# Kernel optimization log

Measured on AMD Instinct MI355X. Metric: run time of the kernel, lower is better.

The kernel has to match this reference:

```python
import jax, jax.numpy as jnp
from jax import lax

D_MODEL = 1024
BATCH = 32
SEQ = 256
DEPTH = 2
DEC_BATCH = 8
DEC_SEQ = 1024
PAST_LEN = 256

GRID_W = 64
Q_BLOCK = 128
CHUNK = 128
HEAD_DIM = 64
ATTN_W = D_MODEL // 2
N_HEADS = ATTN_W // HEAD_DIM
N_KV_HEADS = N_HEADS // 4
KV_W = N_KV_HEADS * HEAD_DIM
LRU_W = D_MODEL // 4
LRU_BLOCKS = 4
LRU_BW = LRU_W // LRU_BLOCKS
CONV_W = 4
RG_C = 8.0
MLP_W = D_MODEL // 4
MLP_GROUPS = 4
MLP_GW = MLP_W // MLP_GROUPS
MIX_W = ATTN_W + LRU_W + MLP_W
IN_W = ATTN_W + 2 * KV_W + 2 * LRU_W + 2 * MLP_W
SPLITS = (ATTN_W, ATTN_W + KV_W, ATTN_W + 2 * KV_W,
          ATTN_W + 2 * KV_W + LRU_W, ATTN_W + 2 * KV_W + 2 * LRU_W)
D_FF = 4 * D_MODEL
ROPE_THETA = 10000.0
ALPHA = (2 * DEPTH) ** 0.25
BETA = (8 * DEPTH) ** -0.25
EPS = 1e-6


def _layernorm(x, g, b):
    xf = x.astype(jnp.float32)
    mu = jnp.mean(xf, -1, keepdims=True)
    var = jnp.mean(jnp.square(xf - mu), -1, keepdims=True)
    return ((xf - mu) * lax.rsqrt(var + EPS) * g + b).astype(x.dtype)


def _rmsnorm(x, g):
    xf = x.astype(jnp.float32)
    return (xf * lax.rsqrt(jnp.mean(xf * xf, -1, keepdims=True) + EPS) * g).astype(x.dtype)


def _axial_rope(x):
    L = x.shape[1]
    rows = L // GRID_W
    pos_row = jnp.repeat(jnp.arange(rows), GRID_W).astype(jnp.float32)
    pos_col = jnp.tile(jnp.arange(GRID_W), rows).astype(jnp.float32)
    n_f = HEAD_DIM // 4
    inv = ROPE_THETA ** (-jnp.arange(n_f, dtype=jnp.float32) / n_f)
    ang = jnp.concatenate([pos_row[:, None] * inv, pos_col[:, None] * inv], -1)
    cos = jnp.cos(ang)[None, :, None, :]
    sin = jnp.sin(ang)[None, :, None, :]
    x1 = x[..., 0::2].astype(jnp.float32)
    x2 = x[..., 1::2].astype(jnp.float32)
    o = jnp.stack([x1 * cos - x2 * sin, x1 * sin + x2 * cos], -1)
    return o.reshape(x.shape).astype(x.dtype)


def _block_attention(q, k, v):
    B, Lq = q.shape[:2]
    G = N_HEADS // N_KV_HEADS
    nb = Lq // Q_BLOCK
    qb = q.reshape(B, nb, Q_BLOCK, N_KV_HEADS, G, HEAD_DIM).transpose(1, 0, 2, 3, 4, 5)
    scale = HEAD_DIM ** -0.5

    def one_block(qblk):
        s = jnp.einsum('bqkgd,btkd->bkgqt', qblk, k).astype(jnp.float32) * scale
        p = jax.nn.softmax(s, axis=-1).astype(v.dtype)
        return jnp.einsum('bkgqt,btkd->bqkgd', p, v)

    o = lax.map(one_block, qb)
    return o.transpose(1, 0, 2, 3, 4, 5).reshape(B, Lq, ATTN_W)


def _dwconv(x, w, b):
    L = x.shape[1]
    left = (CONV_W - 1) // 2
    right = CONV_W - 1 - left
    xp = jnp.pad(x, ((0, 0), (left, right), (0, 0)))
    return sum(xp[:, j:j + L] * w[j] for j in range(CONV_W)) + b


def _rglru_dir(x, wa, ba, wx, bx, lam, h0):
    B, L, _ = x.shape
    xb = x.reshape(B, L, LRU_BLOCKS, LRU_BW)
    r = jax.nn.sigmoid((jnp.einsum('blnc,ncd->blnd', xb, wa).reshape(B, L, LRU_W) + ba).astype(jnp.float32))
    i = jax.nn.sigmoid((jnp.einsum('blnc,ncd->blnd', xb, wx).reshape(B, L, LRU_W) + bx).astype(jnp.float32))
    log_a = -RG_C * jax.nn.softplus(-lam.astype(jnp.float32)) * r
    a = jnp.exp(log_a)
    u = jnp.sqrt(-jnp.expm1(2.0 * log_a)) * i * x.astype(jnp.float32)

    def combine(e1, e2):
        a1, b1 = e1
        a2, b2 = e2
        return a1 * a2, a2 * b1 + b2

    A, Bc = lax.associative_scan(combine, (a, u), axis=1)
    h = A * h0.astype(jnp.float32)[:, None, :] + Bc
    return h, h[:, -1]


def _rglru_bidir(x, lp, h0):
    hf, sf = _rglru_dir(x, lp['wa'][0], lp['ba'][0], lp['wx'][0], lp['bx'][0], lp['lam'][0], h0[:, 0])
    hb, sb = _rglru_dir(jnp.flip(x, 1), lp['wa'][1], lp['ba'][1], lp['wx'][1], lp['bx'][1],
                        lp['lam'][1], h0[:, 1])
    y = (hf + jnp.flip(hb, 1)).astype(x.dtype)
    return y, jnp.stack([sf, sb], 1).astype(x.dtype)


def _chunk_gmlp(zm, lp):
    z = jax.nn.gelu(zm)
    u, v = z[..., :MLP_W], z[..., MLP_W:]
    v = _layernorm(v, lp['mlp_g'], lp['mlp_b'])
    B, L, _ = v.shape
    vb = v.reshape(B, L // CHUNK, CHUNK, MLP_GROUPS, MLP_GW)
    s = jnp.einsum('gpq,bnqgc->bnpgc', lp['ws'], vb) + lp['bs'].T[None, None, :, :, None]
    return u * s.reshape(B, L, MLP_W)


def _mixer(h, lp, ctx):
    B, L, _ = h.shape
    z = h @ lp['w_in']
    q, k, v, xr, gr, zm = jnp.split(z, SPLITS, axis=-1)
    q = _rmsnorm(q.reshape(B, L, N_HEADS, HEAD_DIM), lp['q_g'])
    k = _rmsnorm(k.reshape(B, L, N_KV_HEADS, HEAD_DIM), lp['k_g'])
    v = v.reshape(B, L, N_KV_HEADS, HEAD_DIM)
    if ctx is None:
        attn = _block_attention(q, k, v)
        h0 = jnp.zeros((B, 2, LRU_W), h.dtype)
    else:
        ck, cv, cs = ctx
        keys = jnp.concatenate([ck, _axial_rope(k)], axis=1)
        vals = jnp.concatenate([cv, v], axis=1)
        attn = _block_attention(_axial_rope(q), keys, vals)
        h0 = cs
    xc = _dwconv(xr, lp['conv_w'], lp['conv_b'])
    y_lru, s_fin = _rglru_bidir(xc, lp, h0)
    y_lru = y_lru * jax.nn.gelu(gr)
    y_mlp = _chunk_gmlp(zm, lp)
    out = jnp.concatenate([attn, y_lru, y_mlp], axis=-1) @ lp['w_out']
    return out, k, v, s_fin


def _layer(x, mod, lp, ctx):
    sh1, sc1, g1, sh2, sc2, g2 = jnp.split(mod, 6, axis=-1)
    out, k, v, s = _mixer(x * (1 + sc1) + sh1, lp, ctx)
    x = _layernorm(ALPHA * x + g1 * out, lp['ln1_g'], lp['ln1_b'])
    hff = x * (1 + sc2) + sh2
    f = jnp.square(jax.nn.relu(hff @ lp['w_ff1'] + lp['b_ff1'])) @ lp['w_ff2'] + lp['b_ff2']
    x = _layernorm(ALPHA * x + g2 * f, lp['ln2_g'], lp['ln2_b'])
    return x, k, v, s


def setup_inputs(seed: int = 0) -> dict:
    key = jax.random.key(seed)
    ks = jax.random.split(key, 40)
    nrm = lambda i, shape, s: jax.random.normal(ks[i], shape, jnp.float32) * s
    a8 = jax.random.uniform(ks[20], (DEPTH, 2, LRU_W), jnp.float32, 0.9, 0.999)
    sig = a8 ** (1.0 / RG_C)
    lam = jnp.log(sig) - jnp.log1p(-sig)
    return {
        "x_prompt": nrm(0, (BATCH, SEQ, D_MODEL), 1.0),
        "x_sample": nrm(1, (DEC_BATCH, DEC_SEQ, D_MODEL), 1.0),
        "c": nrm(2, (DEC_BATCH, D_MODEL), 1.0),
        "cache_k": nrm(3, (DEC_BATCH, DEPTH, PAST_LEN, N_KV_HEADS, HEAD_DIM), 1.0),
        "cache_v": nrm(4, (DEC_BATCH, DEPTH, PAST_LEN, N_KV_HEADS, HEAD_DIM), 1.0),
        "state_lru": nrm(5, (DEC_BATCH, DEPTH, 2, LRU_W), 0.5),
        "c_ctx": nrm(6, (D_MODEL,), 1.0),
        "w_ada": nrm(7, (DEPTH, D_MODEL, 6 * D_MODEL), 0.5 * D_MODEL ** -0.5),
        "b_ada": nrm(8, (DEPTH, 6 * D_MODEL), 0.02),
        "w_in": nrm(9, (DEPTH, D_MODEL, IN_W), D_MODEL ** -0.5),
        "q_norm_g": 1.0 + nrm(10, (DEPTH, HEAD_DIM), 0.02),
        "k_norm_g": 1.0 + nrm(11, (DEPTH, HEAD_DIM), 0.02),
        "conv_w": nrm(12, (DEPTH, CONV_W, LRU_W), CONV_W ** -0.5),
        "conv_b": nrm(13, (DEPTH, LRU_W), 0.02),
        "lru_wa": nrm(14, (DEPTH, 2, LRU_BLOCKS, LRU_BW, LRU_BW), LRU_BW ** -0.5),
        "lru_ba": nrm(15, (DEPTH, 2, LRU_W), 0.02),
        "lru_wx": nrm(16, (DEPTH, 2, LRU_BLOCKS, LRU_BW, LRU_BW), LRU_BW ** -0.5),
        "lru_bx": nrm(17, (DEPTH, 2, LRU_W), 0.02),
        "lru_lam": lam,
        "mlp_norm_g": 1.0 + nrm(18, (DEPTH, MLP_W), 0.02),
        "mlp_norm_b": nrm(19, (DEPTH, MLP_W), 0.02),
        "mlp_ws": nrm(21, (DEPTH, MLP_GROUPS, CHUNK, CHUNK), 0.5 * CHUNK ** -0.5),
        "mlp_bs": 1.0 + nrm(22, (DEPTH, MLP_GROUPS, CHUNK), 0.02),
        "w_out": nrm(23, (DEPTH, MIX_W, D_MODEL), BETA * MIX_W ** -0.5),
        "ln1_g": 1.0 + nrm(24, (DEPTH, D_MODEL), 0.02),
        "ln1_b": nrm(25, (DEPTH, D_MODEL), 0.02),
        "w_ff1": nrm(26, (DEPTH, D_MODEL, D_FF), D_MODEL ** -0.5),
        "b_ff1": nrm(27, (DEPTH, D_FF), 0.02),
        "w_ff2": nrm(28, (DEPTH, D_FF, D_MODEL), BETA * D_FF ** -0.5),
        "b_ff2": nrm(29, (DEPTH, D_MODEL), 0.02),
        "ln2_g": 1.0 + nrm(30, (DEPTH, D_MODEL), 0.02),
        "ln2_b": nrm(31, (DEPTH, D_MODEL), 0.02),
    }


def reference(x_prompt, x_sample, c, cache_k, cache_v, state_lru, c_ctx, w_ada, b_ada, w_in,
              q_norm_g, k_norm_g, conv_w, conv_b, lru_wa, lru_ba, lru_wx, lru_bx, lru_lam,
              mlp_norm_g, mlp_norm_b, mlp_ws, mlp_bs, w_out, ln1_g, ln1_b, w_ff1, b_ff1,
              w_ff2, b_ff2, ln2_g, ln2_b):
    y_prompt = x_prompt
    y_sample = x_sample
    new_k, new_v, new_s = [], [], []
    for l in range(DEPTH):
        lp = dict(w_in=w_in[l], q_g=q_norm_g[l], k_g=k_norm_g[l], conv_w=conv_w[l], conv_b=conv_b[l],
                  wa=lru_wa[l], ba=lru_ba[l], wx=lru_wx[l], bx=lru_bx[l], lam=lru_lam[l],
                  mlp_g=mlp_norm_g[l], mlp_b=mlp_norm_b[l], ws=mlp_ws[l], bs=mlp_bs[l],
                  w_out=w_out[l], ln1_g=ln1_g[l], ln1_b=ln1_b[l], w_ff1=w_ff1[l], b_ff1=b_ff1[l],
                  w_ff2=w_ff2[l], b_ff2=b_ff2[l], ln2_g=ln2_g[l], ln2_b=ln2_b[l])
        mod_ctx = (jax.nn.silu(c_ctx) @ w_ada[l] + b_ada[l])[None, None, :]
        mod_lat = (jax.nn.silu(c) @ w_ada[l] + b_ada[l])[:, None, :]
        y_prompt, k_l, v_l, s_l = _layer(y_prompt, mod_ctx, lp, None)
        new_k.append(k_l)
        new_v.append(v_l)
        new_s.append(s_l)
        y_sample, _, _, _ = _layer(y_sample, mod_lat, lp,
                                   (cache_k[:, l], cache_v[:, l], state_lru[:, l]))
    new_cache_k = jnp.stack(new_k, axis=1)
    new_cache_v = jnp.stack(new_v, axis=1)
    new_state_lru = jnp.stack(new_s, axis=1)
    return (y_prompt, y_sample, new_cache_k, new_cache_v, new_state_lru)
```

## Files before the change

### kernel.hip

```cpp
#include <hip/hip_runtime.h>
#include <hip/hip_cooperative_groups.h>
#include <cstdio>
#include <cstdint>
namespace cg = cooperative_groups;

#ifndef MULTI_LAUNCH
#define MULTI_LAUNCH 0
#endif

typedef unsigned short bf16_t;
using bf16x8 = __attribute__((ext_vector_type(8))) short;
using f32x4 = __attribute__((ext_vector_type(4))) float;
#define DEV __device__ __forceinline__
#define VTID ((int)(threadIdx.x & 255))
#define VBID ((int)(blockIdx.x * 2 + (threadIdx.x >> 8)))
#define VNB ((int)(gridDim.x * 2))

constexpr int MT = 16384;
constexpr int NPHASE = 18;
constexpr size_t OFF_YK = 16777216, OFF_YV = OFF_YK + 2097152, OFF_ST = OFF_YV + 2097152;
constexpr float ALPHA = 1.41421356237f;
constexpr float QSCALE = 0.125f * 1.4426950408889634f;
constexpr int SMEM_BYTES = 131072;

struct Params {
  const float *x_prompt, *x_sample, *c, *cache_k, *cache_v, *state_lru, *c_ctx, *w_ada, *b_ada, *w_in,
      *q_g, *k_g, *conv_w, *conv_b, *lru_wa, *lru_ba, *lru_wx, *lru_bx, *lru_lam, *mlp_g, *mlp_b, *mlp_ws, *mlp_bs,
      *w_out, *ln1_g, *ln1_b, *w_ff1, *b_ff1, *w_ff2, *b_ff2, *ln2_g, *ln2_b;
  float* out;
  bf16_t *wt_in, *wt_out, *wt_ff1, *wt_ff2, *wt_lru;
  float *mod, *rope, *cdec;
  bf16_t *abuf;
  bf16_t *zf;
  float *au;
  bf16_t *kb_lat, *vt_lat;
  bf16_t *kb_ctx, *vt_ctx;
  unsigned *bar;
  float *rstat;
};

union U8 { uint4 u; bf16x8 v; bf16_t h[8]; unsigned w[4]; };

DEV float bf2f(bf16_t h) { return __uint_as_float(((unsigned)h) << 16); }
DEV bf16_t f2bf(float f) { unsigned u = __float_as_uint(f); u += 0x7fffu + ((u >> 16) & 1u); return (bf16_t)(u >> 16); }
DEV unsigned pack2(float a, float b) { unsigned r; asm volatile("v_cvt_pk_bf16_f32 %0, %1, %2" : "=v"(r) : "v"(a), "v"(b)); return r; }
DEV float gelu_t(float x) { float y = 0.7978845608028654f * (x + 0.044715f * x * x * x); float t = 1.f - 2.f * __builtin_amdgcn_rcpf(1.f + __expf(2.f * y)); return 0.5f * x * (1.f + t); }
DEV float sigmoidf_(float x) { return __builtin_amdgcn_rcpf(1.f + __expf(-x)); }
DEV int own_row(int x, int r) { return r < 1024 ? (x << 10) + r : 8192 + (x << 10) + (r - 1024); }
DEV int own_panel(int vp) { const int x = vp >> 3, lp = vp & 7; return lp < 4 ? 4 * x + lp : 32 + 4 * x + (lp - 4); }
DEV int xrow(int vm) { const int k = vm >> 11, c = (vm & 2047) >> 3, w = vm & 7; return own_row(c & 7, (k << 8) + ((c >> 3) << 3) + w); }
DEV int cond_of(int m) { return m < 8192 ? 0 : 1 + ((m - 8192) >> 10); }
DEV f32x4 mfma16(bf16x8 a, bf16x8 b, f32x4 c) { return __builtin_amdgcn_mfma_f32_16x16x32_bf16(a, b, c, 0, 0, 0); }
DEV float wave_sum(float v) {
#pragma unroll
  for (int o = 32; o >= 1; o >>= 1) v += __shfl_xor(v, o);
  return v;
}

DEV void transpose_tile(const float* __restrict__ src, bf16_t* __restrict__ dst, int lds_, int ldd, char* smem) {
  float* T = (float*)smem;
  const int tid = VTID;
#pragma unroll
  for (int i = 0; i < 4; ++i) {
    int k = (tid >> 4) + 16 * i, n4 = (tid & 15) * 4;
    float4 v = *(const float4*)(src + (size_t)k * lds_ + n4);
    T[k * 65 + n4 + 0] = v.x; T[k * 65 + n4 + 1] = v.y; T[k * 65 + n4 + 2] = v.z; T[k * 65 + n4 + 3] = v.w;
  }
  __syncthreads();
#pragma unroll
  for (int i = 0; i < 2; ++i) {
    int n = (tid >> 3) + 32 * i, k8 = (tid & 7) * 8;
    U8 o;
#pragma unroll
    for (int j = 0; j < 4; ++j) o.w[j] = pack2(T[(k8 + 2 * j) * 65 + n], T[(k8 + 2 * j + 1) * 65 + n]);
    *(uint4*)(dst + (size_t)n * ldd + k8) = o.u;
  }
  __syncthreads();
}
DEV void transpose_w(const float* __restrict__ W, bf16_t* __restrict__ Wt, int K, int N, int tk, int tn, char* smem) {
  transpose_tile(W + (size_t)(tk * 64) * N + tn * 64, Wt + (size_t)(tn * 64) * K + tk * 64, N, K, smem);
}

DEV void tr_desc(const Params& p, int t, const float*& src, int& lds_, bf16_t*& dst, int& ldd) {
  if (t < 2 * 2768) {
    const int l = t / 2768, r = t % 2768;
    const float* W; bf16_t* Wt; int K, N, tk, tn;
    if (r < 448) { W = p.w_in + (size_t)l * 1024 * 1792; Wt = p.wt_in + (size_t)l * 1792 * 1024; K = 1024; N = 1792; tk = r / 28; tn = r % 28; }
    else if (r < 704) { const int i = r - 448; W = p.w_out + (size_t)l * 1024 * 1024; Wt = p.wt_out + (size_t)l * 1024 * 1024; K = 1024; N = 1024; tk = i / 16; tn = i % 16; }
    else if (r < 1728) { const int i = r - 704; W = p.w_ff1 + (size_t)l * 1024 * 4096; Wt = p.wt_ff1 + (size_t)l * 4096 * 1024; K = 1024; N = 4096; tk = i / 64; tn = i % 64; }
    else if (r < 2752) { const int i = r - 1728; W = p.w_ff2 + (size_t)l * 4096 * 1024; Wt = p.wt_ff2 + (size_t)l * 1024 * 4096; K = 4096; N = 1024; tk = i / 16; tn = i % 16; }
    else {
      const int idx = r - 2752, dir = idx >> 3, blk = (idx >> 1) & 3, mat = idx & 1;
      src = (mat == 0 ? p.lru_wa : p.lru_wx) + (size_t)(((l * 2 + dir) * 4 + blk)) * 4096; lds_ = 64;
      dst = p.wt_lru + (size_t)((((l * 2 + dir) * 4 + blk) * 2 + mat)) * 4096; ldd = 64; return;
    }
    src = W + (size_t)(tk * 64) * N + tn * 64; lds_ = N; dst = Wt + (size_t)(tn * 64) * K + tk * 64; ldd = K;
  } else {
    const int j = t - 2 * 2768, tt = j & 3, kvh = (j >> 2) & 1, l = (j >> 3) & 1, b = j >> 4;
    src = p.cache_v + ((size_t)(b * 2 + l) * 256 + tt * 64) * 128 + kvh * 64; lds_ = 128;
    dst = p.vt_lat + ((size_t)((l * 8 + b) * 2 + kvh) * 64) * 1280 + tt * 64; ldd = 1280;
  }
}

DEV void transpose_all(const Params& p, char* smem) {
  constexpr int NTR = 2 * 2768 + 128;
  float* T = (float*)smem;
  const int tid = VTID, kr = tid >> 4, n4 = (tid & 15) * 4;
  int t = VBID;
  if (t >= NTR) return;
  const float* src; bf16_t* dst; int lds_, ldd;
  tr_desc(p, t, src, lds_, dst, ldd);
  float4 cur[4];
#pragma unroll
  for (int i = 0; i < 4; ++i) cur[i] = *(const float4*)(src + (size_t)(kr + 16 * i) * lds_ + n4);
  while (t < NTR) {
    const int tn = t + VNB;
    const float* nsrc = src; bf16_t* ndst = dst; int nlds = lds_, nldd = ldd;
    float4 nxt[4];
    if (tn < NTR) {
      tr_desc(p, tn, nsrc, nlds, ndst, nldd);
#pragma unroll
      for (int i = 0; i < 4; ++i) nxt[i] = *(const float4*)(nsrc + (size_t)(kr + 16 * i) * nlds + n4);
    }
#pragma unroll
    for (int i = 0; i < 4; ++i) {
      const int k = kr + 16 * i;
      T[k * 65 + n4 + 0] = cur[i].x; T[k * 65 + n4 + 1] = cur[i].y; T[k * 65 + n4 + 2] = cur[i].z; T[k * 65 + n4 + 3] = cur[i].w;
    }
    __syncthreads();
#pragma unroll
    for (int i = 0; i < 2; ++i) {
      const int n = (tid >> 3) + 32 * i, k8 = (tid & 7) * 8;
      U8 o;
#pragma unroll
      for (int j = 0; j < 4; ++j) o.w[j] = pack2(T[(k8 + 2 * j) * 65 + n], T[(k8 + 2 * j + 1) * 65 + n]);
      *(uint4*)(dst + (size_t)n * ldd + k8) = o.u;
    }
    __syncthreads();
    if (tn < NTR) {
#pragma unroll
      for (int i = 0; i < 4; ++i) cur[i] = nxt[i];
    }
    src = nsrc; dst = ndst; lds_ = nlds; ldd = nldd; t = tn;
  }
}

DEV void phase0(const Params& p, char* smem) {
  const int tid = VTID;
  const int NT0 = 192 - 128, NITEMS = 192 + 64 + 2;
  for (int it = VBID; it < NITEMS; it += VNB) {
    if (it < 192) {
      const int l = it / 96, n0 = (it % 96) * 64;
      float* s = (float*)smem;
      float* red = s + 9 * 1024;
      for (int idx = tid; idx < 9 * 1024; idx += 256) {
        int c = idx >> 10, k = idx & 1023;
        float v = (c == 0) ? p.c_ctx[k] : p.c[(c - 1) * 1024 + k];
        s[idx] = v / (1.f + __expf(-v));
      }
      __syncthreads();
      const int w = tid >> 6, lane = tid & 63, cq = lane & 15, ks = lane >> 4;
      const int kbase = (w * 4 + ks) * 64;
      float acc[9][4];
#pragma unroll
      for (int c = 0; c < 9; ++c) { acc[c][0] = 0.f; acc[c][1] = 0.f; acc[c][2] = 0.f; acc[c][3] = 0.f; }
      const float* wp = p.w_ada + ((size_t)l * 1024 + kbase) * 6144 + n0 + cq * 4;
      for (int kb = 0; kb < 64; kb += 16) {
        float4 wv[16];
#pragma unroll
        for (int j = 0; j < 16; ++j) wv[j] = *(const float4*)(wp + (size_t)(kb + j) * 6144);
#pragma unroll
        for (int j = 0; j < 16; ++j)
#pragma unroll
          for (int c = 0; c < 9; ++c) {
            const float sv = s[c * 1024 + kbase + kb + j];
            acc[c][0] += sv * wv[j].x; acc[c][1] += sv * wv[j].y; acc[c][2] += sv * wv[j].z; acc[c][3] += sv * wv[j].w;
          }
      }
#pragma unroll
      for (int c = 0; c < 9; ++c)
#pragma unroll
        for (int e = 0; e < 4; ++e) {
          float a = acc[c][e];
          a += __shfl_xor(a, 16); a += __shfl_xor(a, 32);
          if (ks == 0) red[(w * 9 + c) * 64 + cq * 4 + e] = a;
        }
      __syncthreads();
      for (int idx = tid; idx < 576; idx += 256) {
        int c = idx >> 6, nn = idx & 63;
        float v = red[(0 * 9 + c) * 64 + nn] + red[(1 * 9 + c) * 64 + nn] + red[(2 * 9 + c) * 64 + nn] + red[(3 * 9 + c) * 64 + nn] +
                  p.b_ada[l * 6144 + n0 + nn];
        p.mod[((size_t)l * 9 + c) * 6144 + n0 + nn] = v;
      }
      __syncthreads();
    } else if (it >= NT0 + 128 && it < NT0 + 192) {
      const int j = it - NT0 - 128;
#pragma unroll
      for (int i = 0; i < 4; ++i) {
        const int e = (j * 1024 + i * 256 + tid) * 8;
        const int d = e & 63, kvh = (e >> 6) & 1, t = (e >> 7) & 255, l = (e >> 15) & 1, b = e >> 16;
        const float4 a0 = *(const float4*)(p.cache_k + e), a1 = *(const float4*)(p.cache_k + e + 4);
        U8 o; o.w[0] = pack2(a0.x, a0.y); o.w[1] = pack2(a0.z, a0.w); o.w[2] = pack2(a1.x, a1.y); o.w[3] = pack2(a1.z, a1.w);
        *(uint4*)(p.kb_lat + ((size_t)((l * 8 + b) * 2 + kvh) * 1280 + t) * 64 + d) = o.u;
      }
    } else if (it >= NT0 + 192) {
      if (it == NT0 + 192)
      for (int idx = tid; idx < 1024; idx += 256) {
        int pp = idx >> 4, f = idx & 15;
        float inv = powf(10000.f, -(float)f / 16.f);
        float ang = (float)pp * inv;
        float nrev = rintf(ang * 0.15915494309189535f);
        float r = fmaf(-nrev, 6.28125f, ang);
        r = fmaf(-nrev, 0.0019353071795864769f, r);
        p.rope[idx * 2 + 0] = __cosf(r);
        p.rope[idx * 2 + 1] = __sinf(r);
      }
      if (it == NT0 + 192)
      for (int idx = tid; idx < 1024; idx += 256) {
        const float xn = -p.lru_lam[idx];
        p.cdec[idx] = -8.f * (fmaxf(xn, 0.f) + log1pf(expf(-fabsf(xn))));
      }
    }
  }
  transpose_all(p, smem);
}

DEV void ln_mod_phase(const Params& p, int l, int mode) {
  const int lane = threadIdx.x & 63, w = threadIdx.x >> 6;
  const float* lg = nullptr; const float* lb = nullptr;
  if (mode == 1) { lg = p.ln2_g + (l - 1) * 1024; lb = p.ln2_b + (l - 1) * 1024; }
  else if (mode == 2) { lg = p.ln1_g + l * 1024; lb = p.ln1_b + l * 1024; }
  else if (mode == 3) { lg = p.ln2_g + l * 1024; lb = p.ln2_b + l * 1024; }
  const int shoff = (mode == 2) ? 3072 : 0;
  const int mstride = gridDim.x * 8;
  float4 nv[4];
  {
    const int m = xrow(blockIdx.x * 8 + w);
    const float* src = (mode == 0) ? ((m < 8192) ? p.x_prompt + (size_t)m * 1024 : p.x_sample + (size_t)(m - 8192) * 1024) : p.out + (size_t)m * 1024;
#pragma unroll
    for (int i = 0; i < 4; ++i) nv[i] = *(const float4*)(src + i * 256 + lane * 4);
  }
  for (int vm = blockIdx.x * 8 + w; vm < MT; vm += mstride) {
    const int m = xrow(vm);
    float4 v[4];
#pragma unroll
    for (int i = 0; i < 4; ++i) v[i] = nv[i];
    {
      const int mn = xrow((vm + mstride < MT) ? vm + mstride : vm);
      const float* src = (mode == 0) ? ((mn < 8192) ? p.x_prompt + (size_t)mn * 1024 : p.x_sample + (size_t)(mn - 8192) * 1024) : p.out + (size_t)mn * 1024;
#pragma unroll
      for (int i = 0; i < 4; ++i) nv[i] = *(const float4*)(src + i * 256 + lane * 4);
    }
    if (mode != 0) {
      float s = 0.f;
#pragma unroll
      for (int i = 0; i < 4; ++i) s += v[i].x + v[i].y + v[i].z + v[i].w;
      const float mean = wave_sum(s) * (1.f / 1024.f);
      float s2 = 0.f;
#pragma unroll
      for (int i = 0; i < 4; ++i) { float a = v[i].x - mean, b = v[i].y - mean, c = v[i].z - mean, d = v[i].w - mean; s2 += a * a + b * b + c * c + d * d; }
      const float rstd = rsqrtf(wave_sum(s2) * (1.f / 1024.f) + 1e-6f);
#pragma unroll
      for (int i = 0; i < 4; ++i) {
        float4 g = *(const float4*)(lg + i * 256 + lane * 4), b = *(const float4*)(lb + i * 256 + lane * 4);
        v[i].x = (v[i].x - mean) * rstd * g.x + b.x; v[i].y = (v[i].y - mean) * rstd * g.y + b.y;
        v[i].z = (v[i].z - mean) * rstd * g.z + b.z; v[i].w = (v[i].w - mean) * rstd * g.w + b.w;
        if (mode == 3) *(float4*)(p.out + (size_t)m * 1024 + i * 256 + lane * 4) = v[i];
      }
      if (mode != 3 && lane == 0) *(float2*)(p.rstat + (size_t)m * 2) = make_float2(mean, rstd);
    }
    if (mode != 3) {
      const float* md = p.mod + ((size_t)l * 9 + cond_of(m)) * 6144 + shoff;
#pragma unroll
      for (int i = 0; i < 4; ++i) {
        float4 sh = *(const float4*)(md + i * 256 + lane * 4), sc = *(const float4*)(md + 1024 + i * 256 + lane * 4);
        uint2 o;
        o.x = pack2(v[i].x * (1.f + sc.x) + sh.x, v[i].y * (1.f + sc.y) + sh.y);
        o.y = pack2(v[i].z * (1.f + sc.z) + sh.z, v[i].w * (1.f + sc.w) + sh.w);
        *(uint2*)(p.abuf + (size_t)m * 1024 + i * 256 + lane * 4) = o;
      }
    }
  }
}

#define LAS3 __attribute__((address_space(3)))
namespace g8 {
constexpr int BM = 256, BK = 64, HALF = 128, HTB = HALF * BK * 2, NXCD = 8, WGM = 4;
DEV int lds_byte(int r, int c) { const int st = (r >> 4) * 2 + (c >> 5), rr = r & 15, cc = c & 31, ob = rr * 64 + cc * 2; return st * 1024 + (ob ^ (((ob >> 9) & 1) << 5)); }
DEV void stage_rc(int b, int& R, int& C) { const int st = b / 1024, sb = b % 1024, swz = sb ^ (((sb >> 9) & 1) << 5); R = (st >> 1) * 16 + swz / 64; C = (st & 1) * 32 + (swz % 64) / 2; }
DEV bool unit_of(int i, int nM, int nN, int& pm, int& pn) {
  const int nwg = nM * nN;
  const long L = (long)i * gridDim.x + blockIdx.x; if (L >= nwg) return false;
  int wgid = (int)L; { const int q = nwg / NXCD, r = nwg % NXCD, xcd = wgid % NXCD, off = wgid / NXCD; wgid = (xcd < r ? xcd * (q + 1) : r * (q + 1) + (xcd - r) * q) + off; }
  const int nig = WGM * nN, gid = wgid / nig, fm = gid * WGM, gsz = (nM - fm) < WGM ? (nM - fm) : WGM;
  pm = own_panel(fm + ((wgid % nig) % gsz)); pn = (wgid % nig) / gsz; return true;
}
}

template <int EPI>
DEV void gemm_epilogue(const Params& p, int l, f32x4 (&acc)[2][2][4][2], int pm, int pn, int wr, int wc, int fr, int fq) {
  const int brow = pm * 256, bcol = pn * 256;
  const float* md = p.mod + ((size_t)l * 9 + cond_of(brow)) * 6144;
#pragma unroll
  for (int bj = 0; bj < 2; ++bj)
#pragma unroll
    for (int n = 0; n < 2; ++n) {
      const int col = bcol + bj * 128 + wc * 32 + n * 16 + fq * 4;
      float4 gate = make_float4(0.f, 0.f, 0.f, 0.f), bias = make_float4(0.f, 0.f, 0.f, 0.f);
      if (EPI == 2) gate = *(const float4*)(md + 2048 + col);
      if (EPI == 3) bias = *(const float4*)(p.b_ff1 + l * 4096 + col);
      if (EPI == 4) { gate = *(const float4*)(md + 5120 + col); bias = *(const float4*)(p.b_ff2 + l * 1024 + col); }
#pragma unroll
      for (int ai = 0; ai < 2; ++ai)
#pragma unroll
        for (int m = 0; m < 4; ++m) {
          const int row = brow + ai * 128 + wr * 64 + m * 16 + fr;
          const f32x4 v = acc[ai][bj][m][n];
          if (EPI == 1) {
            uint2 o; o.x = pack2(v[0], v[1]); o.y = pack2(v[2], v[3]);
            *(uint2*)(p.zf + (size_t)row * 1792 + col) = o;
          } else if (EPI == 2) {
            const float* xs = (l == 0) ? ((row < 8192) ? p.x_prompt + (size_t)row * 1024 : p.x_sample + (size_t)(row - 8192) * 1024) : p.out + (size_t)row * 1024;
            const float4 x = *(const float4*)(xs + col);
            *(float4*)(p.out + (size_t)row * 1024 + col) = make_float4(ALPHA * x.x + gate.x * v[0], ALPHA * x.y + gate.y * v[1], ALPHA * x.z + gate.z * v[2], ALPHA * x.w + gate.w * v[3]);
          } else if (EPI == 3) {
            const float t0 = fmaxf(v[0] + bias.x, 0.f), t1 = fmaxf(v[1] + bias.y, 0.f), t2 = fmaxf(v[2] + bias.z, 0.f), t3 = fmaxf(v[3] + bias.w, 0.f);
            uint2 o; o.x = pack2(t0 * t0, t1 * t1); o.y = pack2(t2 * t2, t3 * t3);
            *(uint2*)(p.zf + (size_t)row * 4096 + col) = o;
          } else {
            float* xo = p.out + (size_t)row * 1024 + col;
            const float4 x = *(const float4*)xo;
            *(float4*)xo = make_float4(ALPHA * x.x + gate.x * (v[0] + bias.x), ALPHA * x.y + gate.y * (v[1] + bias.y), ALPHA * x.z + gate.z * (v[2] + bias.z), ALPHA * x.w + gate.w * (v[3] + bias.w));
          }
        }
    }
}

template <int EPI>
DEV void gemm_epilogue_lnres(const Params& p, int l, f32x4 (&acc)[2][2][4][2], int pm, int pn, int wr, int wc, int fr, int fq) {
  const int brow = pm * 256, bcol = pn * 256;
  const float* md = p.mod + ((size_t)l * 9 + cond_of(brow)) * 6144;
  float mean[2][4], rstd[2][4];
  {
    const unsigned so = (unsigned)(brow + wr * 64 + fr) * 2u;
#pragma unroll
    for (int ai = 0; ai < 2; ++ai)
#pragma unroll
      for (int m = 0; m < 4; ++m) { const float2 t = *(const float2*)(p.rstat + (so + (unsigned)((ai * 128 + m * 16) * 2))); mean[ai][m] = t.x; rstd[ai][m] = t.y; }
  }
  const float* lg = (EPI == 2) ? p.ln2_g + (l - 1) * 1024 : p.ln1_g + l * 1024;
  const float* lb = (EPI == 2) ? p.ln2_b + (l - 1) * 1024 : p.ln1_b + l * 1024;
  const unsigned co = (unsigned)(bcol + wc * 32 + fq * 4);
  const unsigned ro = (unsigned)(brow + wr * 64 + fr) * 1024u + co;
#pragma unroll
  for (int bj = 0; bj < 2; ++bj)
#pragma unroll
    for (int n = 0; n < 2; ++n) {
      unsigned col = co + (unsigned)(bj * 128 + n * 16), rb = ro + (unsigned)(bj * 128 + n * 16);
      asm volatile("" : "+v"(col), "+v"(rb));
      float4 gate, bias = make_float4(0.f, 0.f, 0.f, 0.f);
      if (EPI == 2) gate = *(const float4*)(md + 2048 + col);
      else { gate = *(const float4*)(md + 5120 + col); bias = *(const float4*)(p.b_ff2 + l * 1024 + col); }
      const float4 g4 = *(const float4*)(lg + col), b4 = *(const float4*)(lb + col);
#pragma unroll
      for (int ai = 0; ai < 2; ++ai)
#pragma unroll
        for (int m = 0; m < 4; ++m) {
          float* xo = p.out + (rb + (unsigned)((ai * 128 + m * 16) * 1024));
          const float4 x = *(const float4*)xo;
          const float mu = mean[ai][m], rr = rstd[ai][m];
          const f32x4 v = acc[ai][bj][m][n];
          const float x0 = (x.x - mu) * rr * g4.x + b4.x, x1 = (x.y - mu) * rr * g4.y + b4.y, x2 = (x.z - mu) * rr * g4.z + b4.z, x3 = (x.w - mu) * rr * g4.w + b4.w;
          *(float4*)xo = make_float4(ALPHA * x0 + gate.x * (v[0] + bias.x), ALPHA * x1 + gate.y * (v[1] + bias.y), ALPHA * x2 + gate.z * (v[2] + bias.z), ALPHA * x3 + gate.w * (v[3] + bias.w));
        }
    }
}

// ... 511 lines not shown
      *(uint2*)(p.abuf + m * 1024 + 768 + g * 64 + c) = o;
    }
  }
  __syncthreads();
}

DEV void lru_apply_item(const Params& p, int l, int ti2) {
  const int C = VTID;
  const int ti = ti2 >> 1, th = (ti2 & 1) * 32;
  const int m0 = ti * 64;
  int ms, L, b; bool lat = m0 >= 8192;
  if (!lat) { ms = m0 & ~255; L = 256; b = m0 >> 8; } else { ms = 8192 + ((m0 - 8192) & ~1023); L = 1024; b = (m0 - 8192) >> 10; }
  const int k = (m0 - ms) >> 6, nt = L >> 6;
  const float* PCf = p.au; const float* HLf = p.au + (size_t)MT * 256;
  const float* PCb = p.au + (size_t)2 * MT * 256; const float* HLb = p.au + (size_t)3 * MT * 256;
  float cf = lat ? p.state_lru[((size_t)(b * 2 + l) * 2 + 0) * 256 + C] : 0.f;
  float cb = lat ? p.state_lru[((size_t)(b * 2 + l) * 2 + 1) * 256 + C] : 0.f;
  {
    float pc[15], hl[15];
#pragma unroll
    for (int i = 0; i < 15; ++i) {
      const bool act = i < k;
      const size_t e = (size_t)(ms + 64 * i + 63) * 256 + C;
      pc[i] = act ? PCf[e] : 1.f; hl[i] = act ? HLf[e] : 0.f;
    }
#pragma unroll
    for (int i = 0; i < 15; ++i) cf = pc[i] * cf + hl[i];
  }
  {
    float pc[15], hl[15];
#pragma unroll
    for (int i = 0; i < 15; ++i) {
      const int tix = nt - 1 - i;
      const bool act = tix > k;
      const size_t e = (size_t)(ms + 64 * tix) * 256 + C;
      pc[i] = act ? PCb[e] : 1.f; hl[i] = act ? HLb[e] : 0.f;
    }
#pragma unroll
    for (int i = 0; i < 15; ++i) cb = pc[i] * cb + hl[i];
  }
  float hf_last = 0.f, hb_first = 0.f;
#pragma unroll 16
  for (int t = th; t < th + 32; ++t) {
    const size_t m = m0 + t;
    const float hf = PCf[m * 256 + C] * cf + HLf[m * 256 + C];
    const float hb = PCb[m * 256 + C] * cb + HLb[m * 256 + C];
    const float g = gelu_t(bf2f(p.zf[m * 1792 + 1024 + C]));
    p.abuf[m * 1024 + 512 + C] = f2bf((hf + hb) * g);
    if (t == 0) hb_first = hb;
    if (t == 63) hf_last = hf;
  }
  if (!lat) {
    if (k == nt - 1 && th == 32) p.out[OFF_ST + ((size_t)(b * 2 + l) * 2 + 0) * 256 + C] = hf_last;
    if (k == 0 && th == 0) p.out[OFF_ST + ((size_t)(b * 2 + l) * 2 + 1) * 256 + C] = hb_first;
  }
}

DEV void mixer_phase(const Params& p, int l, char* smem_raw, char* smem) {
  {
    const int x = blockIdx.x & 7, j = blockIdx.x >> 3;
#pragma unroll 1
    for (int k = 0; k < 4; ++k) attn_item(p, l, ((k >> 1) << 9) + 64 * x + j + 32 * (k & 1), smem_raw);
  }
  {
    const int x = blockIdx.x & 7, lh = (blockIdx.x >> 3) * 2 + (threadIdx.x >> 8);
    lru_apply_item(p, l, (own_row(x, (lh >> 1) * 64) >> 6) * 2 + (lh & 1));
    gmlp_item(p, l, (own_row(x, (lh >> 2) * 128) >> 7) * 4 + (lh & 3), smem);
  }
}

DEV void prep_phase_full(const Params& p, int l, char* smem) {
  {
    const int xcd = blockIdx.x & 7, lh = (blockIdx.x >> 3) * 2 + (threadIdx.x >> 8);
#pragma unroll 1
    for (int k = 0; k < 2; ++k) { const int li = lh + 64 * k; lru_gate_item(p, l, (own_row(xcd, (li >> 2) * 64) >> 6) * 4 + (li & 3), smem); }
  }
  const int lane = threadIdx.x & 63, mstride = gridDim.x * 8;
  int vm = blockIdx.x * 8 + (threadIdx.x >> 6);
  const int coff = lane < 32 ? 512 + lane * 8 : 1536 + (lane - 32) * 8;
  uint4 n1 = *(const uint4*)(p.zf + (size_t)xrow(vm) * 1792 + coff);
  uint4 n2 = *(const uint4*)(p.zf + (size_t)xrow((vm + mstride < MT) ? vm + mstride : vm) * 1792 + coff);
  for (; vm < MT; vm += mstride) {
    const uint4 c = n1; n1 = n2;
    const int mn = xrow((vm + 2 * mstride < MT) ? vm + 2 * mstride : vm);
    n2 = *(const uint4*)(p.zf + (size_t)mn * 1792 + coff);
    prep_token_row(p, l, xrow(vm), lane, c);
  }
}


#define XB_TMO      128
#define XB_XCNT(j)  (256  + 64 * (j))
#define XB_XSUB(j)  (1280 + 64 * (j))
#define XB_XGEN(j)  (2304 + 64 * (j))
#define XB_TOP      3328
#define XB_TOPGEN   3392
#define XCD_BAR_WORDS 3456
#define XB_SPIN_CAP (1u << 18)
#define LAS __attribute__((address_space(3)))
DEV unsigned xb_ld(unsigned* p) { return __hip_atomic_load(p, __ATOMIC_RELAXED, __HIP_MEMORY_SCOPE_AGENT); }
DEV unsigned xb_add(unsigned* p, unsigned v) { return __hip_atomic_fetch_add(p, v, __ATOMIC_RELAXED, __HIP_MEMORY_SCOPE_AGENT); }
DEV unsigned xb_xcc_id() { return (unsigned)__builtin_amdgcn_s_getreg((3 << 11) | 20) & 0xFu; }
#define XB_SPIN(cond, bar) do { unsigned _sp = 0; while (cond) { __builtin_amdgcn_s_sleep(1); \
    if ((++_sp & 255u) == 0u) { if (xb_ld(&(bar)[XB_TMO])) break; if (_sp > XB_SPIN_CAP) { atomicAdd(&(bar)[XB_TMO], 1u); break; } } } } while (0)
struct XcdBarrier { unsigned* bar; unsigned x; volatile LAS unsigned* st; };
DEV XcdBarrier xcd_barrier_post(unsigned* bar, volatile LAS unsigned* st) {
  XcdBarrier b; b.bar = bar; b.x = xb_xcc_id(); b.st = st;
  if (threadIdx.x == 0) (void)xb_add(&bar[XB_XCNT(b.x)], 1u);
  return b;
}
DEV void xcd_barrier_complete(unsigned* bar, unsigned x, unsigned& nloc, unsigned& nx) {
  const unsigned G = gridDim.x * gridDim.y * gridDim.z;
  unsigned sum, cnt, mine, sp = 0u;
  for (;;) {
    sum = 0u; cnt = 0u; mine = 0u;
#pragma unroll
    for (unsigned j = 0; j < 16; ++j) { const unsigned c = xb_ld(&bar[XB_XCNT(j)]); sum += c; cnt += (c > 0u) ? 1u : 0u; mine = (j == x) ? c : mine; }
    if (sum == G) break;
    __builtin_amdgcn_s_sleep(1);
    if ((++sp & 255u) == 0u) { if (xb_ld(&bar[XB_TMO])) break; if (sp > XB_SPIN_CAP) { atomicAdd(&bar[XB_TMO], 1u); break; } }
  }
  nloc = mine > 0u ? mine : 1u; nx = cnt > 0u ? cnt : 1u;
}
DEV void xcd_barrier(const XcdBarrier& b) {
  asm volatile("s_waitcnt vmcnt(0)" ::: "memory");
  __syncthreads();
  if (threadIdx.x == 0) {
    unsigned* bar = b.bar;
    __builtin_amdgcn_s_waitcnt(0);
    unsigned nloc = b.st[0], nx = b.st[1];
    if (nloc == 0u) { xcd_barrier_complete(bar, b.x, nloc, nx); b.st[0] = nloc; b.st[1] = nx; }
    const unsigned old = xb_add(&bar[XB_XSUB(b.x)], 1u);
    const unsigned gen = old / nloc;
    if (old + 1u == (gen + 1u) * nloc) {
      __builtin_amdgcn_fence(__ATOMIC_RELEASE, "agent");
      asm volatile("s_waitcnt vmcnt(0)" ::: "memory");
      const unsigned og = xb_add(&bar[XB_TOP], 1u);
      const unsigned tg = og / nx;
      if (og + 1u == (tg + 1u) * nx) xb_add(&bar[XB_TOPGEN], 1u);
      else XB_SPIN(xb_ld(&bar[XB_TOPGEN]) == tg, bar);
      __builtin_amdgcn_fence(__ATOMIC_ACQUIRE, "agent");
      xb_add(&bar[XB_XGEN(b.x)], 1u);
      asm volatile("s_waitcnt vmcnt(0)" ::: "memory");
    } else {
      XB_SPIN(xb_ld(&bar[XB_XGEN(b.x)]) == gen, bar);
      __builtin_amdgcn_fence(__ATOMIC_ACQUIRE, "agent");
      asm volatile("s_waitcnt vmcnt(0)" ::: "memory");
    }
  }
  __syncthreads();
}

#define XB_MISMATCH 160
DEV void xcd_barrier_local(const XcdBarrier& b) {
  asm volatile("s_waitcnt vmcnt(0)" ::: "memory");
  __syncthreads();
  if (threadIdx.x == 0) {
    unsigned* bar = b.bar;
    __builtin_amdgcn_s_waitcnt(0);
    const unsigned nloc = b.st[0];
    const unsigned old = xb_add(&bar[XB_XSUB(b.x)], 1u);
    const unsigned gen = old / nloc;
    if (old + 1u == (gen + 1u) * nloc) xb_add(&bar[XB_XGEN(b.x)], 1u);
    else XB_SPIN(xb_ld(&bar[XB_XGEN(b.x)]) == gen, bar);
    __builtin_amdgcn_fence(__ATOMIC_ACQUIRE, "agent");
    asm volatile("s_waitcnt vmcnt(0)" ::: "memory");
  }
  __syncthreads();
}

#define PH(i, call) if (ph_lo <= (i) && (i) < ph_hi) { if ((i) > ph_lo) { if ((i) >= 2 && xcd_local) xcd_barrier_local(xb); else xcd_barrier(xb); } call; }
#define LAYER_REST(l, b) \
  PH(b + 1, gemm_phase<1>(p, l, p.abuf, p.wt_in + (size_t)l * 1792 * 1024, 1792, 1024, (LAS3 unsigned char*)smem_raw)) \
  PH(b + 2, prep_phase_full(p, l, smem)) \
  PH(b + 3, mixer_phase(p, l, smem_raw, smem)) \
  PH(b + 4, gemm_phase<2>(p, l, p.abuf, p.wt_out + (size_t)l * 1024 * 1024, 1024, 1024, (LAS3 unsigned char*)smem_raw)) \
  PH(b + 5, ln_mod_phase(p, l, 2)) \
  PH(b + 6, gemm_phase<3>(p, l, p.abuf, p.wt_ff1 + (size_t)l * 4096 * 1024, 4096, 1024, (LAS3 unsigned char*)smem_raw)) \
  PH(b + 7, gemm_phase<4>(p, l, p.zf, p.wt_ff2 + (size_t)l * 1024 * 4096, 1024, 4096, (LAS3 unsigned char*)smem_raw))

__global__ void __launch_bounds__(512, 2) mega_kernel(Params p, int ph_lo, int ph_hi) {
  extern __shared__ __attribute__((aligned(16))) char smem_raw[];
  char* smem = smem_raw + (threadIdx.x >> 8) * 65536;
  __shared__ uint4 xb_words;
  if (threadIdx.x == 0) xb_words = make_uint4(0u, 0u, 0u, 0u);
  __syncthreads();
  XcdBarrier xb = xcd_barrier_post(p.bar, (volatile LAS unsigned*)&xb_words);
  if (threadIdx.x == 0) atomicOr(&p.bar[XB_MISMATCH + (blockIdx.x & 7u)], 1u << xb.x);
  if (ph_hi > 1000) { cg::grid_group grid = cg::this_grid(); grid.sync(); }
  bool xcd_local = false;
  PH(0, phase0(p, smem))
  PH(1, { unsigned all = 0u; bool one = true;
          for (int c = 0; c < 8; ++c) { const unsigned m = xb_ld(&p.bar[XB_MISMATCH + c]); one = one && (__builtin_popcount(m) == 1); all |= m; }
          xcd_local = one && all == 0xFFu && gridDim.x == 256; }
        ln_mod_phase(p, 0, 0))
#undef LAYER0_P1
  LAYER_REST(0, 1)
  PH(9, ln_mod_phase(p, 1, 1))
  LAYER_REST(1, 9)
  PH(17, ln_mod_phase(p, 1, 3))
}

extern "C" void kernel_launch(void* const* d_in, const int* in_sizes, int n_in, void* d_out, int out_size, void* d_ws, size_t ws_size,
                              hipStream_t stream) {
  static int grid_blocks = 0;
  if (!grid_blocks) {
    int dev = 0, cus = 0, per_cu = 0;
    hipGetDevice(&dev);
    hipDeviceGetAttribute(&cus, hipDeviceAttributeMultiprocessorCount, dev);
    hipFuncSetAttribute((const void*)mega_kernel, hipFuncAttributeMaxDynamicSharedMemorySize, SMEM_BYTES);
    hipOccupancyMaxActiveBlocksPerMultiprocessor(&per_cu, (const void*)mega_kernel, 512, SMEM_BYTES);
    if (per_cu < 1) per_cu = 1;
    if (per_cu > 1) per_cu = 1;
    grid_blocks = cus * per_cu;
  }
  Params p{};
  const float** pin = (const float**)&p;
  for (int i = 0; i < 32; ++i) pin[i] = (const float*)d_in[i];
  p.out = (float*)d_out;
  char* ws = (char*)d_ws;
  size_t off = 0;
  p.bar = (unsigned*)(ws + off); off += 16384;
  p.rstat = (float*)(ws + off); off += (size_t)MT * 2 * 4;
  p.kb_lat = (bf16_t*)(ws + off); off += (size_t)2 * 8 * 2 * 1280 * 64 * 2;
  p.vt_lat = (bf16_t*)(ws + off); off += (size_t)2 * 8 * 2 * 1280 * 64 * 2;
  p.kb_ctx = (bf16_t*)(ws + off); off += (size_t)32 * 2 * 256 * 64 * 2;
  p.vt_ctx = (bf16_t*)(ws + off); off += (size_t)32 * 2 * 256 * 64 * 2;
  p.wt_in = (bf16_t*)(ws + off); off += (size_t)2 * 1792 * 1024 * 2;
  p.wt_out = (bf16_t*)(ws + off); off += (size_t)2 * 1024 * 1024 * 2;
  p.wt_ff1 = (bf16_t*)(ws + off); off += (size_t)2 * 4096 * 1024 * 2;
  p.wt_ff2 = (bf16_t*)(ws + off); off += (size_t)2 * 4096 * 1024 * 2;
  p.wt_lru = (bf16_t*)(ws + off); off += (size_t)64 * 4096 * 2;
  p.mod = (float*)(ws + off); off += (size_t)2 * 9 * 6144 * 4;
  p.rope = (float*)(ws + off); off += (size_t)2048 * 4;
  p.cdec = (float*)(ws + off); off += (size_t)1024 * 4;
  p.abuf = (bf16_t*)(ws + off); off += (size_t)MT * 1024 * 2;
  p.zf = (bf16_t*)(ws + off);
  p.au = (float*)(ws + off + (size_t)MT * 1792 * 2);
  off += (size_t)MT * 4096 * 2;
  if (off > ws_size) { fprintf(stderr, "workspace too small: need %zu have %zu\n", off, ws_size); return; }
  (void)hipMemsetAsync(p.bar, 0, XCD_BAR_WORDS * 4, stream);
#if MULTI_LAUNCH
  for (int ph = 0; ph < NPHASE; ++ph) {
    hipLaunchKernelGGL(mega_kernel, dim3(grid_blocks), dim3(512), SMEM_BYTES, stream, p, ph, ph + 1);
  }
#else
  int lo = 0, hi = NPHASE;
  void* args[] = {&p, &lo, &hi};
  hipError_t e = hipLaunchCooperativeKernel((void*)mega_kernel, dim3(grid_blocks), dim3(512), args, SMEM_BYTES, stream);
  if (e != hipSuccess) fprintf(stderr, "cooperative launch failed: %s (grid %d)\n", hipGetErrorString(e), grid_blocks);
#endif
}
```

Baseline: 1.279 ms.

## Defer non-critical weight transposes off phase 0 and overlap them with layer-0 work

Phase 0 now transposes only the weights needed first (w_in, the LRU weights and the value cache), and leaves w_out/ff1/ff2 to a second list. When the XCD-local barrier mode is active, half of the blocks do those transposes at the start of phase 1 and count completions on a global flag. The w_out GEMM waits on that flag before starting, which shortens the critical path through phase 0. The cost is load imbalance in phase 1, since half the blocks carry extra transpose work, plus a spin-wait before the out-projection. The non-local fallback does the transposes in phase 1 followed by a full barrier.

```diff
diff --git a/kernel.hip b/kernel.hip
--- a/kernel.hip
+++ b/kernel.hip
@@ -102,23 +102,27 @@
   }
 }
 
-DEV void transpose_all(const Params& p, char* smem) {
-  constexpr int NTR = 2 * 2768 + 128;
+DEV int tr_map(int list, int idx) {
+  if (list == 0) return idx < 448 ? idx : (idx < 464 ? 2752 + (idx - 448) : (idx < 480 ? 5520 + (idx - 464) : 5536 + (idx - 480)));
+  return idx < 2304 ? 448 + idx : 2768 + (idx - 2304);
+}
+DEV void transpose_all(const Params& p, char* smem, int list, int hb, int nhb) {
+  const int NTR = list == 0 ? 608 : 5056;
   float* T = (float*)smem;
   const int tid = VTID, kr = tid >> 4, n4 = (tid & 15) * 4;
-  int t = VBID;
+  int t = hb;
   if (t >= NTR) return;
   const float* src; bf16_t* dst; int lds_, ldd;
-  tr_desc(p, t, src, lds_, dst, ldd);
+  tr_desc(p, tr_map(list, t), src, lds_, dst, ldd);
   float4 cur[4];
 #pragma unroll
   for (int i = 0; i < 4; ++i) cur[i] = *(const float4*)(src + (size_t)(kr + 16 * i) * lds_ + n4);
   while (t < NTR) {
-    const int tn = t + VNB;
+    const int tn = t + nhb;
     const float* nsrc = src; bf16_t* ndst = dst; int nlds = lds_, nldd = ldd;
     float4 nxt[4];
     if (tn < NTR) {
-      tr_desc(p, tn, nsrc, nlds, ndst, nldd);
+      tr_desc(p, tr_map(list, tn), nsrc, nlds, ndst, nldd);
 #pragma unroll
       for (int i = 0; i < 4; ++i) nxt[i] = *(const float4*)(nsrc + (size_t)(kr + 16 * i) * nlds + n4);
     }
@@ -222,7 +226,7 @@
       }
     }
   }
-  transpose_all(p, smem);
+  transpose_all(p, smem, 0, VBID, VNB);
 }
 
 DEV void ln_mod_phase(const Params& p, int l, int mode) {
@@ -1040,6 +1044,7 @@
 }
 
 #define XB_MISMATCH 160
+#define XB_WREADY 192
 DEV void xcd_barrier_local(const XcdBarrier& b) {
   asm volatile("s_waitcnt vmcnt(0)" ::: "memory");
   __syncthreads();
@@ -1062,7 +1067,8 @@
   PH(b + 1, gemm_phase<1>(p, l, p.abuf, p.wt_in + (size_t)l * 1792 * 1024, 1792, 1024, (LAS3 unsigned char*)smem_raw)) \
   PH(b + 2, prep_phase_full(p, l, smem)) \
   PH(b + 3, mixer_phase(p, l, smem_raw, smem)) \
-  PH(b + 4, gemm_phase<2>(p, l, p.abuf, p.wt_out + (size_t)l * 1024 * 1024, 1024, 1024, (LAS3 unsigned char*)smem_raw)) \
+  PH(b + 4, if (l == 0 && xcd_local) { if (threadIdx.x == 0) { XB_SPIN(xb_ld(&p.bar[XB_WREADY]) < 128u, p.bar); __builtin_amdgcn_fence(__ATOMIC_ACQUIRE, "agent"); asm volatile("s_waitcnt vmcnt(0)" ::: "memory"); } __syncthreads(); } \
+            gemm_phase<2>(p, l, p.abuf, p.wt_out + (size_t)l * 1024 * 1024, 1024, 1024, (LAS3 unsigned char*)smem_raw)) \
   PH(b + 5, ln_mod_phase(p, l, 2)) \
   PH(b + 6, gemm_phase<3>(p, l, p.abuf, p.wt_ff1 + (size_t)l * 4096 * 1024, 4096, 1024, (LAS3 unsigned char*)smem_raw)) \
   PH(b + 7, gemm_phase<4>(p, l, p.zf, p.wt_ff2 + (size_t)l * 1024 * 4096, 1024, 4096, (LAS3 unsigned char*)smem_raw))
@@ -1081,6 +1087,14 @@
   PH(1, { unsigned all = 0u; bool one = true;
           for (int c = 0; c < 8; ++c) { const unsigned m = xb_ld(&p.bar[XB_MISMATCH + c]); one = one && (__builtin_popcount(m) == 1); all |= m; }
           xcd_local = one && all == 0xFFu && gridDim.x == 256; }
+        if (xcd_local) {
+          if (blockIdx.x & 4u) {
+            transpose_all(p, smem, 1, ((int)(blockIdx.x & 3u) + 4 * (int)(blockIdx.x >> 3)) * 2 + (int)(threadIdx.x >> 8), 256);
+            asm volatile("s_waitcnt vmcnt(0)" ::: "memory");
+            __syncthreads();
+            if (threadIdx.x == 0) { __builtin_amdgcn_fence(__ATOMIC_RELEASE, "agent"); asm volatile("s_waitcnt vmcnt(0)" ::: "memory"); xb_add(&p.bar[XB_WREADY], 1u); }
+          }
+        } else { transpose_all(p, smem, 1, VBID, VNB); xcd_barrier(xb); }
         ln_mod_phase(p, 0, 0))
 #undef LAYER0_P1
   LAYER_REST(0, 1)
```

After: 1.267 ms. About the same (-1.0%).
